# Optimization experiments

Hardware: AMD Instinct MI355X
Metric: run time of the kernel (lower is better)

Reference implementation:

```python
"""Bidirectional hybrid encoder trunk: DEPTH layers, each
  x += 1/2 * SwiGLU(RMSNorm(x))                     (macaron half-step FFN #1)
  h  = RMSNorm(x); u = h @ W_in                       (one combined input projection,
       columns partitioned among GQA / short-conv / MLA / RG-LRU head groups + 4 branch gates)
  branch A: GQA (8 q heads, 2 kv heads) with QK-RMSNorm and 2-D axial rotary, 128-query blocks
  branch B: gated short conv  B * conv3(C * x), centred depthwise width-3 conv
  branch C: MLA (low-rank q / kv latents, decoupled shared rotary key), QK-RMSNorm, 2-D axial rotary
  branch D: Griffin recurrent block: gelu(gate) * (RG-LRU_fwd + RG-LRU_bwd)(conv4(x))
  each branch (width 512) -> D_MODEL via its own slice of W_branch, merged by per-channel
  sigmoid gates from h, summed, then x += merged @ W_out
  x += 1/2 * SwiGLU(RMSNorm(x))                     (macaron half-step FFN #2)
Input x: (BATCH, SEQ, D_MODEL) float32. Output: (BATCH, SEQ, D_MODEL).
"""
import jax, jax.numpy as jnp
from jax import lax
import numpy as np

D_MODEL = 1024
BATCH = 2
SEQ = 16384
DEPTH = 4

GRID_W = 64
Q_BLOCK = 128
ROPE_THETA = 10000.0
EPS = 1e-6
D_FF = 2816
GQA_HEADS = 8
GQA_KV_HEADS = 2
GQA_HEAD_DIM = 64
SC_WIDTH = 512
SC_KERNEL = 3
MLA_HEADS = 8
MLA_Q_LORA = 384
MLA_KV_LORA = 256
MLA_NOPE = 64
MLA_ROPE = 32
MLA_V = 64
LRU_WIDTH = 512
LRU_BLOCKS = 8
LRU_BLOCK_W = LRU_WIDTH // LRU_BLOCKS
LRU_CONV = 4
LRU_C = 8.0
N_BRANCH = 4
BRANCH_W = 512
IN_SIZES = (
    GQA_HEADS * GQA_HEAD_DIM,
    GQA_KV_HEADS * GQA_HEAD_DIM,
    GQA_KV_HEADS * GQA_HEAD_DIM,
    3 * SC_WIDTH,
    MLA_Q_LORA,
    MLA_KV_LORA,
    MLA_ROPE,
    2 * LRU_WIDTH,
    N_BRANCH * D_MODEL,
)
IN_TOTAL = sum(IN_SIZES)


def rmsnorm(x, g):
    xf = x.astype(jnp.float32)
    y = xf * lax.rsqrt(jnp.mean(xf * xf, axis=-1, keepdims=True) + EPS)
    return (y * g.astype(jnp.float32)).astype(x.dtype)


def swiglu_ffn(x, g, wi, wo):
    gate, up = jnp.split(rmsnorm(x, g) @ wi, 2, axis=-1)
    return (jax.nn.silu(gate) * up) @ wo


def rope_angles(pos, dim):
    inv = ROPE_THETA ** (-jnp.arange(0, dim, 2, dtype=jnp.float32) / dim)
    return pos[:, None] * inv[None, :]


def apply_rope_1d(x, ang):
    cos = jnp.cos(ang)[None, :, None, :].astype(x.dtype)
    sin = jnp.sin(ang)[None, :, None, :].astype(x.dtype)
    x1, x2 = jnp.split(x, 2, axis=-1)
    return jnp.concatenate([x1 * cos - x2 * sin, x2 * cos + x1 * sin], axis=-1)


def apply_axial_rope(x, ang_row, ang_col):
    half = x.shape[-1] // 2
    return jnp.concatenate([apply_rope_1d(x[..., :half], ang_row),
                            apply_rope_1d(x[..., half:], ang_col)], axis=-1)


def block_attention(q, k, v):
    b, hk, g, s, d = q.shape
    nb = s // Q_BLOCK
    qb = jnp.moveaxis(q.reshape(b, hk, g, nb, Q_BLOCK, d), 3, 0)
    scale = d ** -0.5

    def one_block(qi):
        sc = jnp.einsum('bkgqd,bksd->bkgqs', qi, k).astype(jnp.float32) * scale
        p = jax.nn.softmax(sc, axis=-1).astype(v.dtype)
        return jnp.einsum('bkgqs,bksv->bkgqv', p, v)

    o = lax.map(one_block, qb)
    return jnp.moveaxis(o, 0, 3).reshape(b, hk, g, s, v.shape[-1])


def dwconv(x, w, bias, left):
    width = w.shape[0]
    s = x.shape[1]
    xp = jnp.pad(x, ((0, 0), (left, width - 1 - left), (0, 0)))
    out = bias
    for tap in range(width):
        out = out + w[tap] * xp[:, tap:tap + s]
    return out


def gqa_mixer(q, k, v, qn, kn, ang_r, ang_c):
    b, s, _ = q.shape
    grp = GQA_HEADS // GQA_KV_HEADS
    q = q.reshape(b, s, GQA_HEADS, GQA_HEAD_DIM)
    k = k.reshape(b, s, GQA_KV_HEADS, GQA_HEAD_DIM)
    v = v.reshape(b, s, GQA_KV_HEADS, GQA_HEAD_DIM)
    q = apply_axial_rope(rmsnorm(q, qn), ang_r, ang_c)
    k = apply_axial_rope(rmsnorm(k, kn), ang_r, ang_c)
    qh = q.reshape(b, s, GQA_KV_HEADS, grp, GQA_HEAD_DIM).transpose(0, 2, 3, 1, 4)
    o = block_attention(qh, k.transpose(0, 2, 1, 3), v.transpose(0, 2, 1, 3))
    return o.transpose(0, 3, 1, 2, 4).reshape(b, s, GQA_HEADS * GQA_HEAD_DIM)


def shortconv_mixer(u, w, bias):
    bg, cg, xs = jnp.split(u, 3, axis=-1)
    return bg * dwconv(cg * xs, w, bias, left=SC_KERNEL // 2)


def mla_mixer(q_lat, kv_lat, k_rope, qa_norm, wq_up, kva_norm, wkv_up, qn, kn, ang_r, ang_c):
    b, s, _ = q_lat.shape
    q = (rmsnorm(q_lat, qa_norm) @ wq_up).reshape(b, s, MLA_HEADS, MLA_NOPE + MLA_ROPE)
    kv = (rmsnorm(kv_lat, kva_norm) @ wkv_up).reshape(b, s, MLA_HEADS, MLA_NOPE + MLA_V)
    k_nope, v = kv[..., :MLA_NOPE], kv[..., MLA_NOPE:]
    k_r = jnp.broadcast_to(k_rope[:, :, None, :], (b, s, MLA_HEADS, MLA_ROPE))
    k = jnp.concatenate([k_nope, k_r], axis=-1)
    q = rmsnorm(q, qn)
    k = rmsnorm(k, kn)
    q = jnp.concatenate([q[..., :MLA_NOPE], apply_axial_rope(q[..., MLA_NOPE:], ang_r, ang_c)], axis=-1)
    k = jnp.concatenate([k[..., :MLA_NOPE], apply_axial_rope(k[..., MLA_NOPE:], ang_r, ang_c)], axis=-1)
    qh = q.transpose(0, 2, 1, 3)[:, :, None]
    o = block_attention(qh, k.transpose(0, 2, 1, 3), v.transpose(0, 2, 1, 3))
    return o[:, :, 0].transpose(0, 2, 1, 3).reshape(b, s, MLA_HEADS * MLA_V)


def linear_scan(a, bval):
    def combine(left, right):
        a1, b1 = left
        a2, b2 = right
        return a1 * a2, a2 * b1 + b2
    return lax.associative_scan(combine, (a, bval), axis=1)[1]


def rglru_direction(xc, wa, ba, wx, bx, lam, reverse):
    b, s, w = xc.shape
    xh = xc.reshape(b, s, LRU_BLOCKS, LRU_BLOCK_W)
    r = jax.nn.sigmoid(jnp.einsum('bsnc,ncd->bsnd', xh, wa).reshape(b, s, w) + ba)
    i = jax.nn.sigmoid(jnp.einsum('bsnc,ncd->bsnd', xh, wx).reshape(b, s, w) + bx)
    log_a = -LRU_C * r * jax.nn.softplus(-lam)
    a = jnp.exp(log_a)
    mult = jnp.sqrt(-jnp.expm1(2.0 * log_a))
    bval = mult * (i * xc)
    if reverse:
        return jnp.flip(linear_scan(jnp.flip(a, 1), jnp.flip(bval, 1)), 1)
    return linear_scan(a, bval)


def rglru_mixer(u, conv_w, conv_b, wa, ba, wx, bx, lam):
    gate, xb = jnp.split(u, 2, axis=-1)
    xc = dwconv(xb, conv_w, conv_b, left=LRU_CONV // 2)
    h = (rglru_direction(xc, wa[0], ba[0], wx[0], bx[0], lam[0], False)
         + rglru_direction(xc, wa[1], ba[1], wx[1], bx[1], lam[1], True))
    return jax.nn.gelu(gate) * h


def setup_inputs(seed: int = 0) -> dict:
    key = jax.random.key(seed)
    ks = iter(jax.random.split(key, 32))
    L, D = DEPTH, D_MODEL
    f32 = jnp.float32

    def nrm(shape, fan_in):
        return jax.random.normal(next(ks), shape, f32) * fan_in ** -0.5

    def gain(shape):
        return 1.0 + 0.05 * jax.random.normal(next(ks), shape, f32)

    def bias(shape, scale=0.02):
        return scale * jax.random.normal(next(ks), shape, f32)

    def lru_lambda(shape):
        a0 = jax.random.uniform(next(ks), shape, f32, minval=0.9, maxval=0.999)
        a_base = a0 ** (1.0 / LRU_C)
        return jnp.log(a_base) - jnp.log1p(-a_base)

    return {
        "x": jax.random.normal(next(ks), (BATCH, SEQ, D), f32),
        "ffn1_norm": gain((L, D)),
        "ffn1_wi": nrm((L, D, 2 * D_FF), D),
        "ffn1_wo": nrm((L, D_FF, D), D_FF),
        "mix_norm": gain((L, D)),
        "w_in": nrm((L, D, IN_TOTAL), D),
        "gqa_q_norm": gain((L, GQA_HEAD_DIM)),
        "gqa_k_norm": gain((L, GQA_HEAD_DIM)),
        "sc_conv_w": nrm((L, SC_KERNEL, SC_WIDTH), SC_KERNEL),
        "sc_conv_b": bias((L, SC_WIDTH)),
        "mla_qa_norm": gain((L, MLA_Q_LORA)),
        "mla_wq_up": nrm((L, MLA_Q_LORA, MLA_HEADS * (MLA_NOPE + MLA_ROPE)), MLA_Q_LORA),
        "mla_kva_norm": gain((L, MLA_KV_LORA)),
        "mla_wkv_up": nrm((L, MLA_KV_LORA, MLA_HEADS * (MLA_NOPE + MLA_V)), MLA_KV_LORA),
        "mla_q_norm": gain((L, MLA_NOPE + MLA_ROPE)),
        "mla_k_norm": gain((L, MLA_NOPE + MLA_ROPE)),
        "lru_conv_w": nrm((L, LRU_CONV, LRU_WIDTH), LRU_CONV),
        "lru_conv_b": bias((L, LRU_WIDTH)),
        "lru_wa": nrm((L, 2, LRU_BLOCKS, LRU_BLOCK_W, LRU_BLOCK_W), LRU_BLOCK_W),
        "lru_ba": bias((L, 2, LRU_WIDTH), 0.1),
        "lru_wx": nrm((L, 2, LRU_BLOCKS, LRU_BLOCK_W, LRU_BLOCK_W), LRU_BLOCK_W),
        "lru_bx": bias((L, 2, LRU_WIDTH), 0.1),
        "lru_lambda": lru_lambda((L, 2, LRU_WIDTH)),
        "w_branch": nrm((L, N_BRANCH, BRANCH_W, D), BRANCH_W),
        "w_out": nrm((L, D, D), D),
        "ffn2_norm": gain((L, D)),
        "ffn2_wi": nrm((L, D, 2 * D_FF), D),
        "ffn2_wo": nrm((L, D_FF, D), D_FF),
    }


def reference(x, ffn1_norm, ffn1_wi, ffn1_wo, mix_norm, w_in, gqa_q_norm, gqa_k_norm,
              sc_conv_w, sc_conv_b, mla_qa_norm, mla_wq_up, mla_kva_norm, mla_wkv_up,
              mla_q_norm, mla_k_norm, lru_conv_w, lru_conv_b, lru_wa, lru_ba, lru_wx,
              lru_bx, lru_lambda, w_branch, w_out, ffn2_norm, ffn2_wi, ffn2_wo):
    b, s, d = x.shape
    rows = s // GRID_W
    row_pos = jnp.repeat(jnp.arange(rows, dtype=jnp.float32), GRID_W)
    col_pos = jnp.tile(jnp.arange(GRID_W, dtype=jnp.float32), rows)
    gqa_ang_r = rope_angles(row_pos, GQA_HEAD_DIM // 2)
    gqa_ang_c = rope_angles(col_pos, GQA_HEAD_DIM // 2)
    mla_ang_r = rope_angles(row_pos, MLA_ROPE // 2)
    mla_ang_c = rope_angles(col_pos, MLA_ROPE // 2)
    split_idx = np.cumsum(IN_SIZES)[:-1].tolist()

    for l in range(DEPTH):
        x = x + 0.5 * swiglu_ffn(x, ffn1_norm[l], ffn1_wi[l], ffn1_wo[l])

        h = rmsnorm(x, mix_norm[l])
        (a_q, a_k, a_v, sc_u, c_qlat, c_kvlat, c_krope, lru_u, gate_lin) = jnp.split(
            h @ w_in[l], split_idx, axis=-1)
        o_a = gqa_mixer(a_q, a_k, a_v, gqa_q_norm[l], gqa_k_norm[l], gqa_ang_r, gqa_ang_c)
        o_b = shortconv_mixer(sc_u, sc_conv_w[l], sc_conv_b[l])
        o_c = mla_mixer(c_qlat, c_kvlat, c_krope, mla_qa_norm[l], mla_wq_up[l],
                        mla_kva_norm[l], mla_wkv_up[l], mla_q_norm[l], mla_k_norm[l],
                        mla_ang_r, mla_ang_c)
        o_d = rglru_mixer(lru_u, lru_conv_w[l], lru_conv_b[l], lru_wa[l], lru_ba[l],
                          lru_wx[l], lru_bx[l], lru_lambda[l])
        branches = jnp.stack([o_a, o_b, o_c, o_d], axis=2)
        y = jnp.einsum('bsnc,ncd->bsnd', branches, w_branch[l])
        g = jax.nn.sigmoid(gate_lin.reshape(b, s, N_BRANCH, d))
        merged = jnp.sum(g * y, axis=2)
        x = x + merged @ w_out[l]

        x = x + 0.5 * swiglu_ffn(x, ffn2_norm[l], ffn2_wi[l], ffn2_wo[l])
    return x
```

## Files before the change

kernel.hip:

```cpp
#include <hip/hip_runtime.h>
#include <hip/hip_bf16.h>
#include <hip/hip_cooperative_groups.h>
#include <cstdio>
namespace cg = cooperative_groups;

typedef unsigned short u16;
using bf16x8 = __attribute__((ext_vector_type(8))) short;
using f32x4 = __attribute__((ext_vector_type(4))) float;
using f32x16 = __attribute__((ext_vector_type(16))) float;
typedef __bf16 bf16x2_t __attribute__((ext_vector_type(2)));
typedef float f32x2_t __attribute__((ext_vector_type(2)));
#define DI __device__ __forceinline__

constexpr int T_ = 32768, S_ = 16384, DM = 1024, DFF = 2816, NL = 4;
constexpr int UW = 4096;
constexpr int UQ = 0, UK = 512, UV = 640, USC = 768, UQLAT = 2304, UKVLAT = 2688, ULRU = 2944, UKROPE = 3968;
constexpr int NTHR = 512;
constexpr int MAXGRID = 256;

constexpr size_t O_WI1 = 0;
constexpr size_t O_WO1 = O_WI1 + (size_t)5632 * 1024;
constexpr size_t O_WIN = O_WO1 + (size_t)1024 * 2816;
constexpr size_t O_WQUP = O_WIN + (size_t)8192 * 1024;
constexpr size_t O_WKVUP = O_WQUP + (size_t)768 * 384;
// ... 4 lines not shown
constexpr size_t W_ELEMS = O_WO2 + (size_t)1024 * 2816;

constexpr size_t AL(size_t x) { return (x + 255) & ~(size_t)255; }
constexpr size_t B_WB = 0;
constexpr size_t B_H = AL(B_WB + W_ELEMS * 2);
constexpr size_t B_U = AL(B_H + (size_t)T_ * 1024 * 2);
constexpr size_t B_R = AL(B_U + (size_t)T_ * UW * 2);
constexpr size_t B_QM = B_R;
constexpr size_t B_KVM = AL(B_QM + (size_t)T_ * 768 * 2);
constexpr size_t B_VTM = AL(B_KVM + (size_t)T_ * 1024 * 2);
constexpr size_t B_VTG = AL(B_VTM + (size_t)T_ * 512 * 2);
constexpr size_t B_MERGED = B_R;
constexpr size_t B_SCR = AL(B_MERGED + (size_t)T_ * 1024 * 2);
constexpr size_t SCR_PER_BLOCK = (size_t)NTHR * 192 * 4;
constexpr size_t B_REND1 = AL(B_VTG + (size_t)T_ * 128 * 2);
constexpr size_t B_REND2 = AL(B_SCR + SCR_PER_BLOCK * MAXGRID);
constexpr size_t B_SMALL = (B_REND1 > B_REND2 ? B_REND1 : B_REND2);
constexpr size_t B_TABG_R = B_SMALL;
constexpr size_t B_TABG_C = AL(B_TABG_R + 256 * 16 * 8);
constexpr size_t B_TABM_R = AL(B_TABG_C + 64 * 16 * 8);
constexpr size_t B_TABM_C = AL(B_TABM_R + 256 * 8 * 8);
constexpr size_t B_SUMM = AL(B_TABM_C + 64 * 8 * 8);
constexpr size_t B_CARRY = AL(B_SUMM + (size_t)2 * 2 * 256 * 512 * 8);
constexpr size_t B_BAR = AL(B_CARRY + (size_t)2 * 2 * 256 * 512 * 4);
constexpr size_t BAR_BYTES = 3456 * 4;
constexpr size_t B_END = AL(B_BAR + BAR_BYTES);

struct Params {
  const float* in[28];
  float* out;
  char* ws;
};

typedef const __attribute__((address_space(4))) Params CParams;

DI u16 f2bf(float x) { unsigned u = __float_as_uint(x); u += 0x7fffu + ((u >> 16) & 1u); return (u16)(u >> 16); }
DI float bf2f(u16 b) { return __uint_as_float(((unsigned)b) << 16); }
DI unsigned pack2(float a, float b) { f32x2_t v = {a, b}; bf16x2_t r = __builtin_convertvector(v, bf16x2_t); return __builtin_bit_cast(unsigned, r); }
DI float lo2f(unsigned p) { return __uint_as_float(p << 16); }
DI float hi2f(unsigned p) { return __uint_as_float(p & 0xffff0000u); }
DI float shx(float v, int o, int lane) { return __int_as_float(__builtin_amdgcn_ds_bpermute((lane ^ o) << 2, __float_as_int(v))); }
DI float wave_sum(float v, int lane) {
#pragma unroll
  for (int o = 32; o >= 1; o >>= 1) v += shx(v, o, lane);
  return v;
}
typedef unsigned v2u_t __attribute__((ext_vector_type(2)));
DI float wsum_dpp(float v) {
  v += __int_as_float(__builtin_amdgcn_update_dpp(0, __float_as_int(v), 0xB1, 0xF, 0xF, true));
  v += __int_as_float(__builtin_amdgcn_update_dpp(0, __float_as_int(v), 0x4E, 0xF, 0xF, true));
  v += __int_as_float(__builtin_amdgcn_update_dpp(0, __float_as_int(v), 0x141, 0xF, 0xF, true));
  v += __int_as_float(__builtin_amdgcn_update_dpp(0, __float_as_int(v), 0x140, 0xF, 0xF, true));
  v2u_t a = __builtin_amdgcn_permlane16_swap(__float_as_uint(v), __float_as_uint(v), false, false);
  v = __uint_as_float(a[0]) + __uint_as_float(a[1]);
  v2u_t b = __builtin_amdgcn_permlane32_swap(__float_as_uint(v), __float_as_uint(v), false, false);
  return __uint_as_float(b[0]) + __uint_as_float(b[1]);
}
DI float xor16_(float y, int lane) {
  v2u_t a = __builtin_amdgcn_permlane16_swap(__float_as_uint(y), __float_as_uint(y), false, false);
  return (lane & 16) ? __uint_as_float(a[0]) : __uint_as_float(a[1]);
}
DI float xor4_(float y) {
  float t = __int_as_float(__builtin_amdgcn_update_dpp(0, __float_as_int(y), 0x141, 0xF, 0xF, true));
  return __int_as_float(__builtin_amdgcn_update_dpp(0, __float_as_int(t), 0x1B, 0xF, 0xF, true));
}
DI float rcp_(float x) { return __builtin_amdgcn_rcpf(x); }
DI float sigmoidf_(float x) { return rcp_(1.f + __expf(-x)); }
DI float softplus_neg(float lm) {
  float e = __expf(-lm);
  return (e < 0.03f) ? e * (1.f - e * (0.5f - e * (1.f / 3.f - 0.25f * e))) : __logf(1.f + e);
}
DI float one_minus_exp(float z) {
  return (z > -0.25f) ? -z * (1.f + z * (0.5f + z * (1.f / 6.f + z * (1.f / 24.f + z * (1.f / 120.f))))) : 1.f - __expf(z);
}
DI float tanh_(float y) { return 1.f - 2.f * rcp_(1.f + __expf(2.f * y)); }
DI int tid_() { int t = threadIdx.x; asm volatile("" : "+v"(t)); return t; }
DI int permkey(int k) { return (k & ~12) | ((k & 4) << 1) | ((k & 8) >> 1); }

constexpr int BM = 256, BK = 64, HALF = 128, HT = HALF * BK;
DI int lds_byte(int r, int c) {
  int st = (r >> 4) * 2 + (c >> 5), rr = r & 15, cc = c & 31, ob = rr * 64 + cc * 2;
  return st * 1024 + (ob ^ (((ob >> 9) & 1) << 5));
}
DI void stage_rc(int b, int& R, int& C) {
  int st = b / 1024, sb = b % 1024, swz = sb ^ (((sb >> 9) & 1) << 5);
  R = (st >> 1) * 16 + swz / 64; C = (st & 1) * 32 + (swz % 64) / 2;
}

typedef f32x4 acc_t[4][4];
constexpr int BN = 128;

template <bool LOWREG = false, class Epi>
DI void gemm_tile(const u16* __restrict__ A, int lda, const u16* __restrict__ Bt, int ldb, int K, int brow, int bcol, Epi epi,
               bool preloaded = false, bool hasNext = false, int nbrow = 0, int nbcol = 0) {
  const int tid = tid_();
  extern __shared__ __attribute__((aligned(16))) char smem[];
  u16* shm = (u16*)smem;
#define SA(b, h) (shm + ((b) * 3 + (h)) * HT)
#define SB(b) (shm + ((b) * 3 + 2) * HT)
#define STAGE(P, BASE, LD, br, kt, O0, O1) do { const u16* _gb = (BASE) + (size_t)(br) * (LD) + (size_t)(kt) * BK; \
    __builtin_amdgcn_global_load_lds((const unsigned*)(_gb + (O0)), (__attribute__((address_space(3))) unsigned*)((char*)(P) + tid * 16), 16, 0, 0); \
    __builtin_amdgcn_global_load_lds((const unsigned*)(_gb + (O1)), (__attribute__((address_space(3))) unsigned*)((char*)(P) + tid * 16 + 8192), 16, 0, 0); } while (0)
#define STAGEA(P, br, kt) STAGE(P, A, lda, br, kt, oA0, oA1)
#define STAGEB(P, br, kt) STAGE(P, Bt, ldb, br, kt, oB0, oB1)
#define STAGE_ALL(bufi, kt) do { STAGEA(SA(bufi, 0), brow, kt); STAGEA(SA(bufi, 1), brow + HALF, kt); STAGEB(SB(bufi), bcol, kt); } while (0)
#define STAGE_NEXT(bufi, kt) do { STAGEA(SA(bufi, 0), nbrow, kt); STAGEA(SA(bufi, 1), nbrow + HALF, kt); STAGEB(SB(bufi), nbcol, kt); } while (0)
#define WAIT_V(n) asm volatile("s_waitcnt vmcnt(" #n ")" ::: "memory")
#define BAR __builtin_amdgcn_s_barrier()

  if (!preloaded) {
    asm volatile("s_waitcnt vmcnt(0)" ::: "memory");
    __syncthreads();
  }
  const int wid = tid >> 6, lane = tid & 63, wr = wid >> 1, wc = wid & 1, fr = lane & 15, fq = lane >> 4;
  acc_t acc;
#pragma unroll
  for (int m = 0; m < 4; ++m)
#pragma unroll
    for (int n = 0; n < 4; ++n) acc[m][n] = f32x4{0.f, 0.f, 0.f, 0.f};
  const int nt = K / BK;
  unsigned oA0, oA1, oB0, oB1;
  { int _r, _c; stage_rc(tid * 16, _r, _c); oA0 = _r * lda + _c; oB0 = _r * ldb + _c;
    stage_rc(tid * 16 + 8192, _r, _c); oA1 = _r * lda + _c; oB1 = _r * ldb + _c; }
  if (!preloaded) {
    STAGE_ALL(0, 0);
    if (nt > 1) STAGE_ALL(1, 1);
  }
  int b = 0;
  if (LOWREG) {
#pragma unroll 1
    for (int t = 0; t < nt; ++t) {
      if (t + 1 < nt) WAIT_V(6); else WAIT_V(0);
      BAR;
      if (t + 2 < nt) { const int b2 = (b == 0) ? 2 : b - 1; STAGE_ALL(b2, t + 2); }
      const char* pa = (const char*)SA(b, wr >> 1);
      const char* pb = (const char*)SB(b);
#pragma unroll
      for (int k = 0; k < 2; ++k) {
        bf16x8 At[4], Bf[4];
#pragma unroll
        for (int m = 0; m < 4; ++m) At[m] = *reinterpret_cast<const bf16x8*>(pa + lds_byte((wr & 1) * 64 + m * 16 + fr, k * 32 + fq * 8));
#pragma unroll
        for (int n = 0; n < 4; ++n) Bf[n] = *reinterpret_cast<const bf16x8*>(pb + lds_byte(wc * 64 + n * 16 + fr, k * 32 + fq * 8));
#pragma unroll
        for (int m = 0; m < 4; ++m)
#pragma unroll
          for (int n = 0; n < 4; ++n) acc[m][n] = __builtin_amdgcn_mfma_f32_16x16x32_bf16(Bf[n], At[m], acc[m][n], 0, 0, 0);
        __builtin_amdgcn_sched_barrier(0);
      }
      b = (b == 2) ? 0 : b + 1;
    }
  } else {
    const int grp = wid >> 2;
    if (!preloaded) {
      if (nt > 1) WAIT_V(6); else WAIT_V(0);
      __syncthreads();
    }
    if (grp == 1) BAR;
#pragma unroll 1
    for (int t = 0; t < nt; ++t) {
      const char* pa = (const char*)SA(b, wr >> 1);
      const char* pb = (const char*)SB(b);
      bf16x8 At[4][2], Bf[4][2];
#pragma unroll
      for (int m = 0; m < 4; ++m)
#pragma unroll
        for (int k = 0; k < 2; ++k) At[m][k] = *reinterpret_cast<const bf16x8*>(pa + lds_byte((wr & 1) * 64 + m * 16 + fr, k * 32 + fq * 8));
#pragma unroll
      for (int n = 0; n < 4; ++n)
#pragma unroll
        for (int k = 0; k < 2; ++k) Bf[n][k] = *reinterpret_cast<const bf16x8*>(pb + lds_byte(wc * 64 + n * 16 + fr, k * 32 + fq * 8));
      if (t + 2 < nt) { const int b2 = (b == 0) ? 2 : b - 1; STAGE_ALL(b2, t + 2); WAIT_V(6); } else { WAIT_V(0); }
      asm volatile("s_waitcnt lgkmcnt(0)" ::: "memory");
      __builtin_amdgcn_sched_barrier(0);
      BAR;
      __builtin_amdgcn_sched_barrier(0);
      const bool fillB = hasNext && grp == 1 && t == nt - 1;
      if (fillB) { STAGE_NEXT(0, 0); STAGE_NEXT(1, 1); }
      __builtin_amdgcn_s_setprio(1);
#pragma unroll
      for (int k = 0; k < 2; ++k)
#pragma unroll
        for (int m = 0; m < 4; ++m)
#pragma unroll
          for (int n = 0; n < 4; ++n) acc[m][n] = __builtin_amdgcn_mfma_f32_16x16x32_bf16(Bf[n][k], At[m][k], acc[m][n], 0, 0, 0);
      __builtin_amdgcn_s_setprio(0);
      if (fillB) WAIT_V(0);
      __builtin_amdgcn_sched_barrier(0);
      BAR;
      __builtin_amdgcn_sched_barrier(0);
      b = (b == 2) ? 0 : b + 1;
    }
    if (hasNext && grp == 0) { STAGE_NEXT(0, 0); STAGE_NEXT(1, 1); }
    epi(acc, brow, bcol);
    if (grp == 0) { if (hasNext) WAIT_V(0); BAR; }
  }
  if (LOWREG) epi(acc, brow, bcol);
#undef SA
#undef SB
}

#define EPI_IDS const int tid = tid_(); const int wid = tid >> 6, lane = tid & 63, wr = wid >> 1, wc = wid & 1, fr = lane & 15, fq = lane >> 4; (void)wr; (void)wc; (void)fr; (void)fq;

struct EpiStoreBf16 {
  u16* out; int ld;
  DI void operator()(acc_t& acc, int brow, int bcol) const {
    EPI_IDS
#pragma unroll
    for (int m = 0; m < 4; ++m)
#pragma unroll
      for (int n = 0; n < 4; ++n) {
        int row = brow + wr * 64 + m * 16 + fr, col = bcol + wc * 64 + n * 16 + fq * 4;
        uint2 v = {pack2(acc[m][n][0], acc[m][n][1]), pack2(acc[m][n][2], acc[m][n][3])};
        *(uint2*)(out + (unsigned)(row * ld + col)) = v;
      }
  }
};
struct EpiSwiglu {
  u16* out;
  DI void operator()(acc_t& acc, int brow, int bcol) const {
    EPI_IDS
    const int cb = (bcol >> 7) * 64 + wc * 32;
#pragma unroll
    for (int m = 0; m < 4; ++m)
#pragma unroll
      for (int n = 0; n < 2; ++n) {
        int row = brow + wr * 64 + m * 16 + fr, col = cb + n * 16 + fq * 4;
        float r[4];
#pragma unroll
        for (int j = 0; j < 4; ++j) { float g = acc[m][n][j], u = acc[m][n + 2][j]; r[j] = g * sigmoidf_(g) * u; }
        uint2 v = {pack2(r[0], r[1]), pack2(r[2], r[3])};
        *(uint2*)(out + (unsigned)(row * DFF + col)) = v;
      }
  }
};
struct EpiResid {
  float* x; float c;
  DI void operator()(acc_t& acc, int brow, int bcol) const {
    EPI_IDS
    f32x4 v[16];
#pragma unroll
    for (int m = 0; m < 4; ++m)
#pragma unroll
      for (int n = 0; n < 4; ++n) {
        const int row = brow + wr * 64 + m * 16 + fr, col = bcol + wc * 64 + n * 16 + fq * 4;
        v[m * 4 + n] = *(const f32x4*)(x + (unsigned)(row * DM + col));
      }
    asm volatile("" : "+v"(v[0]), "+v"(v[1]), "+v"(v[2]), "+v"(v[3]), "+v"(v[4]), "+v"(v[5]), "+v"(v[6]), "+v"(v[7]));
    asm volatile("" : "+v"(v[8]), "+v"(v[9]), "+v"(v[10]), "+v"(v[11]), "+v"(v[12]), "+v"(v[13]), "+v"(v[14]), "+v"(v[15]));
#pragma unroll
    for (int m = 0; m < 4; ++m)
#pragma unroll
      for (int n = 0; n < 4; ++n) {
        const int row = brow + wr * 64 + m * 16 + fr, col = bcol + wc * 64 + n * 16 + fq * 4;
        f32x4 w = v[m * 4 + n];
        w[0] += c * acc[m][n][0]; w[1] += c * acc[m][n][1]; w[2] += c * acc[m][n][2]; w[3] += c * acc[m][n][3];
        *(f32x4*)(x + (unsigned)(row * DM + col)) = w;
      }
  }
};
struct EpiGateReg {
  unsigned* gp;
  DI void operator()(acc_t& acc, int brow, int bcol) const {
    int e = 0;
#pragma unroll
    for (int m = 0; m < 4; ++m)
#pragma unroll
      for (int n = 0; n < 4; ++n)
#pragma unroll
        for (int j = 0; j < 4; j += 2) { gp[e] = pack2(sigmoidf_(acc[m][n][j]), sigmoidf_(acc[m][n][j + 1])); ++e; }
  }
};
struct EpiMergeReg {
  const unsigned* gp; unsigned* macc;
  DI void operator()(acc_t& acc, int brow, int bcol) const {
    int e = 0;
#pragma unroll
    for (int m = 0; m < 4; ++m)
#pragma unroll
      for (int n = 0; n < 4; ++n)
#pragma unroll
        for (int j = 0; j < 4; j += 2) {
          macc[e] = pack2(lo2f(macc[e]) + lo2f(gp[e]) * acc[m][n][j], hi2f(macc[e]) + hi2f(gp[e]) * acc[m][n][j + 1]);
          ++e;
        }
  }
};

DI void tile_map(int tile, int nM, int nN, int& pm, int& pn) {
  const int WGM = 8;
  int nig = WGM * nN, gid = tile / nig, fm = gid * WGM, gsz = min(nM - fm, WGM);
  pm = fm + ((tile % nig) % gsz); pn = (tile % nig) / gsz;
}

DI int map_col(int mode, int np) {
  if (mode == 0) return np;
  if (mode == 1) { int tile = np >> 7, wc = (np >> 6) & 1, half = (np >> 5) & 1, c = np & 31; return half * DFF + tile * 64 + wc * 32 + c; }
  if (np < 2944) return np;
  if (np < 3968) return np + 32;
  if (np < 4000) return np - 1024;
  if (np < 4096) return -1;
  return np - 96;
}
DI void conv_tile(const float* __restrict__ src, u16* __restrict__ dst, int K, int Nsrc, int mode, int tile) {
  const int tid = tid_();
  extern __shared__ __attribute__((aligned(16))) char smem[];
  float* ts = (float*)smem;
  const int nkt = K / 128;
  const int nt_ = tile / nkt, kt = tile % nkt;
  const int n0 = nt_ * 32, k0 = kt * 128;
  const int ns = map_col(mode, n0);
  __syncthreads();
  {
    int n = tid & 31, k = tid >> 5;
    float v[8];
#pragma unroll
    for (int p = 0; p < 8; ++p) v[p] = (ns >= 0) ? src[(size_t)(k0 + k + 16 * p) * Nsrc + ns + n] : 0.f;
#pragma unroll
    for (int p = 0; p < 8; ++p) ts[(k + 16 * p) * 33 + n] = v[p];
  }
  __syncthreads();
  {
    int n = tid >> 4, kc = (tid & 15) * 8;
    uint4 v;
    v.x = pack2(ts[(kc + 0) * 33 + n], ts[(kc + 1) * 33 + n]);
    v.y = pack2(ts[(kc + 2) * 33 + n], ts[(kc + 3) * 33 + n]);
    v.z = pack2(ts[(kc + 4) * 33 + n], ts[(kc + 5) * 33 + n]);
    v.w = pack2(ts[(kc + 6) * 33 + n], ts[(kc + 7) * 33 + n]);
    *(uint4*)(dst + (size_t)(n0 + n) * K + k0 + kc) = v;
  }
}
DI void phase_convert(CParams& p, int layer) {
  u16* wb = (u16*)(p.ws + B_WB);
  for (int item = blockIdx.x;; item += gridDim.x) {
    int t = item;
    const float* src; u16* dst; int K, Nsrc, Ndst, mode;
#define JOB(SRC, DST, K_, NSRC_, NDST_, MODE_) { int cnt = ((NDST_) / 32) * ((K_) / 128); if (t < cnt) { src = (SRC); dst = (DST); K = (K_); Nsrc = (NSRC_); Ndst = (NDST_); mode = (MODE_); goto found; } t -= cnt; }
    JOB(p.in[2] + (size_t)layer * 1024 * 5632, wb + O_WI1, 1024, 5632, 5632, 1)
    JOB(p.in[3] + (size_t)layer * 2816 * 1024, wb + O_WO1, 2816, 1024, 1024, 0)
    JOB(p.in[5] + (size_t)layer * 1024 * 8096, wb + O_WIN, 1024, 8096, 8192, 2)
    JOB(p.in[11] + (size_t)layer * 384 * 768, wb + O_WQUP, 384, 768, 768, 0)
    JOB(p.in[13] + (size_t)layer * 256 * 1024, wb + O_WKVUP, 256, 1024, 1024, 0)
    JOB(p.in[23] + (size_t)(layer * 4 + 0) * 512 * 1024, wb + O_WBR + (size_t)0 * 1024 * 512, 512, 1024, 1024, 0)
    JOB(p.in[23] + (size_t)(layer * 4 + 1) * 512 * 1024, wb + O_WBR + (size_t)1 * 1024 * 512, 512, 1024, 1024, 0)
    JOB(p.in[23] + (size_t)(layer * 4 + 2) * 512 * 1024, wb + O_WBR + (size_t)2 * 1024 * 512, 512, 1024, 1024, 0)
    JOB(p.in[23] + (size_t)(layer * 4 + 3) * 512 * 1024, wb + O_WBR + (size_t)3 * 1024 * 512, 512, 1024, 1024, 0)
    JOB(p.in[24] + (size_t)layer * 1024 * 1024, wb + O_WOUT, 1024, 1024, 1024, 0)
    JOB(p.in[26] + (size_t)layer * 1024 * 5632, wb + O_WI2, 1024, 5632, 5632, 1)
// ... 142 lines not shown
      for (int k = 0; k < 6; ++k) ur[UQLAT + lane + 64 * k] = f2bf(xq[k] * rs * qanr[k]);
      float rs2 = rsqrtf(ss[11] * (1.f / 256.f) + 1e-6f);
#pragma unroll
      for (int k = 0; k < 4; ++k) ur[UKVLAT + lane + 64 * k] = f2bf(xk[k] * rs2 * kvanr[k]);
    }
    {
      const int c0 = lane * 8;
      float accv[8];
#pragma unroll
      for (int e = 0; e < 8; ++e) accv[e] = scbr[e];
#pragma unroll
      for (int k = 0; k < 3; ++k) {
        const unsigned cgs[4] = {d.cg[k].x, d.cg[k].y, d.cg[k].z, d.cg[k].w}; const unsigned xss[4] = {d.xs[k].x, d.xs[k].y, d.xs[k].z, d.xs[k].w};
#pragma unroll
        for (int e = 0; e < 4; ++e) {
          accv[2 * e] += scwr[k][2 * e] * (lo2f(cgs[e]) * lo2f(xss[e]));
          accv[2 * e + 1] += scwr[k][2 * e + 1] * (hi2f(cgs[e]) * hi2f(xss[e]));
        }
      }
      const uint4 bg = d.bg;
      uint4 o;
      o.x = pack2(lo2f(bg.x) * accv[0], hi2f(bg.x) * accv[1]);
      o.y = pack2(lo2f(bg.y) * accv[2], hi2f(bg.y) * accv[3]);
      o.z = pack2(lo2f(bg.z) * accv[4], hi2f(bg.z) * accv[5]);
      o.w = pack2(lo2f(bg.w) * accv[6], hi2f(bg.w) * accv[7]);
      *(uint4*)(ur + USC + c0) = o;
    }
  }
  {
    u16* ls = (u16*)smem;
    int tok = tid >> 3, ch = tid & 7;
    const u16* src = u + (size_t)(tb + tok) * UW + UV + ch * 16;
    uint4 a = *(const uint4*)src, c = *(const uint4*)(src + 8);
    const unsigned w[8] = {a.x, a.y, a.z, a.w, c.x, c.y, c.z, c.w};
    int pt = permkey(tok);
#pragma unroll
    for (int e = 0; e < 8; ++e) {
      ls[(ch * 16 + 2 * e) * 72 + pt] = (u16)(w[e] & 0xffff);
      ls[(ch * 16 + 2 * e + 1) * 72 + pt] = (u16)(w[e] >> 16);
    }
    __syncthreads();
    u16* vtg = (u16*)(p.ws + B_VTG);
#pragma unroll
    for (int k = 0; k < 2; ++k) {
      int idx = tid + 512 * k, row = idx >> 3, c8 = idx & 7;
      uint4 v = *(const uint4*)(ls + row * 72 + c8 * 8);
      *(uint4*)(vtg + ((size_t)(b * 2 + (row >> 6)) * 64 + (row & 63)) * S_ + sb + c8 * 8) = v;
    }
  }
}

DI void lru_phase(CParams& p, int layer, int pass, int bid, int nblk, unsigned* qctr = nullptr, volatile unsigned __attribute__((address_space(3)))* qslot = nullptr) {
  const int tid = tid_();
  extern __shared__ __attribute__((aligned(16))) char smem[];
  u16* xcb = (u16*)smem;
  float* xcf = (float*)(smem + 64 * 72 * 2);
  float* G = xcf + 64 * 64;
  float2* part = (float2*)(G + 4 * 64 * 64);
  u16* u = (u16*)(p.ws + B_U);
  const float* cw = p.in[16] + layer * 4 * 512; const float* cb = p.in[17] + layer * 512;
  const float* lam = p.in[22] + (size_t)layer * 2 * 512;
  const int wid = tid >> 6, lane = tid & 63;
  const int mi = wid >> 1, dh = wid & 1, r = lane & 31, hh = lane >> 5, mdir = mi >> 1;
  const int ctok = tid >> 3, ccg = (tid & 7) * 8;
  const int ec = tid & 63;
  const int sdir = tid >> 8, ssub = (tid >> 6) & 3;
  int nbPrev = -1;
  bf16x8 wf[4]; float bs = 0.f, sp0 = 0.f, sp1 = 0.f;
  float cwr[4][8], cbr[8];
  const int qcls = (bid >> 3) & 7;
#pragma unroll 1
  for (int item = bid;; item += nblk) {
    if (qctr) {
      if (tid == 0) *qslot = atomicAdd(qctr + qcls, 1u);
      __syncthreads();
      const unsigned tk = *qslot;
      if (tk >= 512u) break;
      item = (int)tk * 8 + qcls;
    } else if (item >= 4096) break;
    const int nb = item & 7, j = (item >> 3) & 255, b = item >> 11;
    const int c0 = nb * 64, s0 = j * 64;
    if (nb != nbPrev) {
      nbPrev = nb;
      const float* W = ((mi & 1) ? p.in[20] : p.in[18]) + ((size_t)((layer * 2 + mdir) * 8 + nb)) * 64 * 64;
      const float* bias = ((mi & 1) ? p.in[21] : p.in[19]) + (size_t)(layer * 2 + mdir) * 512 + c0;
#pragma unroll
      for (int ks = 0; ks < 4; ++ks) {
        unsigned bw[4];
#pragma unroll
        for (int jj = 0; jj < 4; ++jj) {
          float w0 = W[(16 * ks + 8 * hh + 2 * jj) * 64 + 32 * dh + r];
          float w1 = W[(16 * ks + 8 * hh + 2 * jj + 1) * 64 + 32 * dh + r];
          bw[jj] = pack2(w0, w1);
        }
        uint4 bq = {bw[0], bw[1], bw[2], bw[3]};
        wf[ks] = __builtin_bit_cast(bf16x8, bq);
      }
      bs = bias[32 * dh + r];
      sp0 = softplus_neg(lam[c0 + ec]); sp1 = softplus_neg(lam[512 + c0 + ec]);
#pragma unroll
      for (int e = 0; e < 8; ++e) {
        cbr[e] = cb[c0 + ccg + e];
#pragma unroll
        for (int k = 0; k < 4; ++k) cwr[k][e] = cw[k * 512 + c0 + ccg + e];
      }
    }
    __syncthreads();
    {
      float a[8];
#pragma unroll
      for (int e = 0; e < 8; ++e) a[e] = cbr[e];
#pragma unroll
      for (int k = 0; k < 4; ++k) {
        int s2 = s0 + ctok + k - 2;
        if (s2 >= 0 && s2 < S_) {
          uint4 xv = *(const uint4*)(u + (size_t)(b * S_ + s2) * UW + ULRU + 512 + c0 + ccg);
          const unsigned w[4] = {xv.x, xv.y, xv.z, xv.w};
#pragma unroll
          for (int e = 0; e < 4; ++e) {
            a[2 * e] += cwr[k][2 * e] * lo2f(w[e]);
            a[2 * e + 1] += cwr[k][2 * e + 1] * hi2f(w[e]);
          }
        }
      }
#pragma unroll
      for (int e = 0; e < 8; ++e) xcf[ctok * 64 + ccg + e] = a[e];
      uint4 o = {pack2(a[0], a[1]), pack2(a[2], a[3]), pack2(a[4], a[5]), pack2(a[6], a[7])};
      *(uint4*)(xcb + ctok * 72 + ccg) = o;
    }
    u16* gp = u + (size_t)(b * S_ + s0 + ctok) * UW + ULRU + c0 + ccg;
    uint4 gv = {0, 0, 0, 0};
    if (pass == 3) gv = *(const uint4*)gp;
    __syncthreads();
    {
      f32x16 acc0, acc1;
#pragma unroll
      for (int i = 0; i < 16; ++i) { acc0[i] = 0.f; acc1[i] = 0.f; }
#pragma unroll
      for (int ks = 0; ks < 4; ++ks) {
        bf16x8 a0 = *(const bf16x8*)(xcb + (r)*72 + 16 * ks + 8 * hh);
        bf16x8 a1 = *(const bf16x8*)(xcb + (32 + r) * 72 + 16 * ks + 8 * hh);
        acc0 = __builtin_amdgcn_mfma_f32_32x32x16_bf16(a0, wf[ks], acc0, 0, 0, 0);
        acc1 = __builtin_amdgcn_mfma_f32_32x32x16_bf16(a1, wf[ks], acc1, 0, 0, 0);
      }
#pragma unroll
      for (int i = 0; i < 16; ++i) {
        int row = (i & 3) + 8 * (i >> 2) + 4 * hh;
        G[(mi * 64 + row) * 64 + 32 * dh + r] = sigmoidf_(acc0[i] + bs);
        G[(mi * 64 + 32 + row) * 64 + 32 * dh + r] = sigmoidf_(acc1[i] + bs);
      }
    }
    __syncthreads();
    {
#pragma unroll
      for (int k = 0; k < 16; ++k) {
        const int dir = k >> 3, tok = (tid >> 6) + 8 * (k & 7);
        const float sp = dir ? sp1 : sp0;
        float rr = G[((2 * dir) * 64 + tok) * 64 + ec], ii = G[((2 * dir + 1) * 64 + tok) * 64 + ec];
        float la = -8.f * rr * sp;
        float av = __expf(la);
        float mult = __builtin_amdgcn_sqrtf(one_minus_exp(2.f * la));
        G[((2 * dir) * 64 + tok) * 64 + ec] = av;
        G[((2 * dir + 1) * 64 + tok) * 64 + ec] = mult * ii * xcf[tok * 64 + ec];
      }
    }
    __syncthreads();
    {
      float* Ga = G + (2 * sdir) * 4096; float* Gb = G + (2 * sdir + 1) * 4096;
      const int tb = ssub * 16;
      float hv = 0.f, P = 1.f;
#pragma unroll
      for (int k = 0; k < 16; ++k) { int t = tb + (sdir ? 15 - k : k); float a = Ga[t * 64 + ec]; hv = a * hv + Gb[t * 64 + ec]; P *= a; }
      part[(sdir * 4 + ssub) * 64 + ec] = make_float2(P, hv);
      __syncthreads();
      const size_t sidx = ((size_t)((b * 2 + sdir) * 256 + j)) * 512 + c0 + ec;
      if (pass == 1) {
        if (ssub == 0) {
          float Pt = 1.f, ht = 0.f;
#pragma unroll
          for (int q = 0; q < 4; ++q) { float2 pq = part[(sdir * 4 + (sdir ? 3 - q : q)) * 64 + ec]; ht = pq.x * ht + pq.y; Pt *= pq.x; }
          ((float2*)(p.ws + B_SUMM))[sidx] = make_float2(Pt, ht);
        }
      } else {
        float cin = ((const float*)(p.ws + B_CARRY))[sidx];
#pragma unroll
        for (int q = 0; q < 3; ++q) {
          const int sq = sdir ? 3 - q : q;
          const bool before = sdir ? (sq > ssub) : (sq < ssub);
          float2 pq = part[(sdir * 4 + sq) * 64 + ec];
          if (before) cin = pq.x * cin + pq.y;
        }
        hv = cin;
#pragma unroll
        for (int k = 0; k < 16; ++k) { int t = tb + (sdir ? 15 - k : k); float a = Ga[t * 64 + ec]; hv = a * hv + Gb[t * 64 + ec]; Gb[t * 64 + ec] = hv; }
      }
    }
    if (pass == 3) {
      __syncthreads();
      const unsigned w[4] = {gv.x, gv.y, gv.z, gv.w};
      float o[8];
#pragma unroll
      for (int e = 0; e < 8; ++e) {
        float g = (e & 1) ? hi2f(w[e >> 1]) : lo2f(w[e >> 1]);
        float ge = 0.5f * g * (1.f + tanh_(0.7978845608028654f * (g + 0.044715f * g * g * g)));
        o[e] = ge * (G[(1 * 64 + ctok) * 64 + ccg + e] + G[(3 * 64 + ctok) * 64 + ccg + e]);
      }
      uint4 ov = {pack2(o[0], o[1]), pack2(o[2], o[3]), pack2(o[4], o[5]), pack2(o[6], o[7])};
      *(uint4*)gp = ov;
    }
  }
}
DI void lru_carry(CParams& p, int blk) {
  const int tid = tid_();
  int id = blk * NTHR + tid;
  int c = id & 511, dir = (id >> 9) & 1, b = id >> 10;
  const float2* __restrict__ sm = (const float2*)(p.ws + B_SUMM) + (size_t)(b * 2 + dir) * 256 * 512 + c;
  float* __restrict__ cr = (float*)(p.ws + B_CARRY) + (size_t)(b * 2 + dir) * 256 * 512 + c;
  float cin = 0.f;
#pragma unroll 1
  for (int k0 = 0; k0 < 256; k0 += 32) {
    float2 ab[32];
#pragma unroll
    for (int i = 0; i < 32; ++i) { const int j = dir ? 255 - (k0 + i) : (k0 + i); ab[i] = sm[(size_t)j * 512]; }
#pragma unroll
    for (int i = 0; i < 32; ++i) {
      const int j = dir ? 255 - (k0 + i) : (k0 + i);
      cr[(size_t)j * 512] = cin;
      cin = ab[i].x * cin + ab[i].y;
    }
  }
}

template <int D>
DI void attn_tile(const u16* __restrict__ Qp, int ldq, const u16* __restrict__ Kp, int ldk, const u16* __restrict__ Vt,
                  u16* __restrict__ Op, int ldo, int q0, float cs, float mc) {
  const int tid = tid_();
  extern __shared__ __attribute__((aligned(16))) char smem[];
  constexpr int KS = D * 2 + 16, VS = 144, KB = 64 * KS, VB = 64 * VS, BUF = KB + VB;
  constexpr int NKS = D / 16, CPR = D / 8;
  constexpr int NIT = S_ / 64;
  const int wid = tid >> 6, lane = tid & 63, r = lane & 31, hh = lane >> 5, grp = wid >> 2;
  __syncthreads();
  bf16x8 qf[NKS];
  {
    const u16* qr = Qp + (size_t)(q0 + wid * 32 + r) * ldq + 8 * hh;
#pragma unroll
    for (int ks = 0; ks < NKS; ++ks) qf[ks] = *(const bf16x8*)(qr + 16 * ks);
  }
  f32x16 o0, o1, s0, s1;
#pragma unroll
  for (int i = 0; i < 16; ++i) { o0[i] = 0.f; o1[i] = 0.f; }
  float lsum0 = 0.f, lsum1 = 0.f;
  uint4 kr0, kr1, vr;
  const int vrow = tid >> 3, vch = tid & 7;
  int krow0, kch0, krow1 = 0, kch1 = 0;
  if (D == 64) { krow0 = tid >> 3; kch0 = tid & 7; }
  else { krow0 = tid / CPR; kch0 = tid % CPR; int i2 = tid + 512; krow1 = i2 / CPR; kch1 = i2 % CPR; }
  const bool k2 = (D == 96) && (tid < 256);
  kr1 = uint4{0, 0, 0, 0};
#define LOADT(key0) do { kr0 = *(const uint4*)(Kp + (size_t)((key0) + krow0) * ldk + kch0 * 8); \
    if (k2) kr1 = *(const uint4*)(Kp + (size_t)((key0) + krow1) * ldk + kch1 * 8); \
    vr = *(const uint4*)(Vt + (size_t)vrow * S_ + (key0) + vch * 8); } while (0)
#define STORET(bufi) do { char* bb = smem + (bufi) * BUF; *(uint4*)(bb + krow0 * KS + kch0 * 16) = kr0; \
    if (k2) *(uint4*)(bb + krow1 * KS + kch1 * 16) = kr1; \
    *(uint4*)(bb + KB + vrow * VS + vch * 16) = vr; } while (0)
#define LOADKF(bufi) do { const char* kb_ = smem + (bufi) * BUF + r * KS + 16 * hh; \
    _Pragma("unroll") for (int ks = 0; ks < NKS; ++ks) { kf0[ks] = *(const bf16x8*)(kb_ + 32 * ks); kf1[ks] = *(const bf16x8*)(kb_ + 32 * KS + 32 * ks); } } while (0)
#define SMMA() do { const f32x16 z_ = {0.f, 0.f, 0.f, 0.f, 0.f, 0.f, 0.f, 0.f, 0.f, 0.f, 0.f, 0.f, 0.f, 0.f, 0.f, 0.f}; \
    s0 = __builtin_amdgcn_mfma_f32_32x32x16_bf16(kf0[0], qf[0], z_, 0, 0, 0); \
    s1 = __builtin_amdgcn_mfma_f32_32x32x16_bf16(kf1[0], qf[0], z_, 0, 0, 0); \
    _Pragma("unroll") for (int ks = 1; ks < NKS; ++ks) { s0 = __builtin_amdgcn_mfma_f32_32x32x16_bf16(kf0[ks], qf[ks], s0, 0, 0, 0); \
      s1 = __builtin_amdgcn_mfma_f32_32x32x16_bf16(kf1[ks], qf[ks], s1, 0, 0, 0); } } while (0)
#define BARX do { __builtin_amdgcn_sched_barrier(0); asm volatile("s_waitcnt lgkmcnt(0)" ::: "memory"); __builtin_amdgcn_s_barrier(); __builtin_amdgcn_sched_barrier(0); } while (0)
  bf16x8 kf0[NKS], kf1[NKS];
  LOADT(0); STORET(0);
  LOADT(64); STORET(1);
  __syncthreads();
  LOADT(128);
  LOADKF(0);
  SMMA();
  if (grp == 1) BARX;
#pragma unroll 1
  for (int it = 0; it < NIT; ++it) {
    bf16x8 pf[2][2];
    if (mc != 0.f) {
#pragma unroll
      for (int i = 0; i < 16; ++i) { s0[i] -= mc; s1[i] -= mc; }
    }
#pragma unroll
    for (int i = 0; i < 16; ++i) {
      s0[i] = __builtin_amdgcn_exp2f(s0[i]); s1[i] = __builtin_amdgcn_exp2f(s1[i]);
      lsum0 += s0[i]; lsum1 += s1[i];
    }
#pragma unroll
    for (int st = 0; st < 2; ++st) {
      uint4 a = {pack2(s0[8 * st], s0[8 * st + 1]), pack2(s0[8 * st + 2], s0[8 * st + 3]), pack2(s0[8 * st + 4], s0[8 * st + 5]), pack2(s0[8 * st + 6], s0[8 * st + 7])};
      uint4 c = {pack2(s1[8 * st], s1[8 * st + 1]), pack2(s1[8 * st + 2], s1[8 * st + 3]), pack2(s1[8 * st + 4], s1[8 * st + 5]), pack2(s1[8 * st + 6], s1[8 * st + 7])};
      pf[0][st] = __builtin_bit_cast(bf16x8, a); pf[1][st] = __builtin_bit_cast(bf16x8, c);
    }
    if (it + 2 < NIT) STORET((it + 2) & 3);
    if (it + 3 < NIT) LOADT((it + 3) * 64);
    if (it + 1 < NIT) LOADKF((it + 1) & 3);
    BARX;
    __builtin_amdgcn_s_setprio(1);
    {
      const char* vb = smem + (it & 3) * BUF + KB + r * VS + 16 * hh;
      bf16x8 v0[2], v1[2];
#pragma unroll
      for (int q = 0; q < 2; ++q) { v0[q] = *(const bf16x8*)(vb + 32 * q); v1[q] = *(const bf16x8*)(vb + 32 * VS + 32 * q); }
      if (it + 1 < NIT) SMMA();
#pragma unroll
      for (int q = 0; q < 2; ++q) {
        o0 = __builtin_amdgcn_mfma_f32_32x32x16_bf16(v0[q], pf[0][q], o0, 0, 0, 0);
        o1 = __builtin_amdgcn_mfma_f32_32x32x16_bf16(v1[q], pf[0][q], o1, 0, 0, 0);
      }
#pragma unroll
      for (int q = 0; q < 2; ++q) { v0[q] = *(const bf16x8*)(vb + 64 + 32 * q); v1[q] = *(const bf16x8*)(vb + 32 * VS + 64 + 32 * q); }
#pragma unroll
      for (int q = 0; q < 2; ++q) {
        o0 = __builtin_amdgcn_mfma_f32_32x32x16_bf16(v0[q], pf[1][q], o0, 0, 0, 0);
        o1 = __builtin_amdgcn_mfma_f32_32x32x16_bf16(v1[q], pf[1][q], o1, 0, 0, 0);
      }
    }
    __builtin_amdgcn_s_setprio(0);
    BARX;
  }
  if (grp == 0) BARX;
#undef LOADT
#undef STORET
#undef LOADKF
#undef SMMA
#undef BARX
  float lsum = lsum0 + lsum1;
  lsum += shx(lsum, 32, lane);
  const float inv = rcp_(lsum);
  u16* orow = Op + (size_t)(q0 + wid * 32 + r) * ldo;
#pragma unroll
  for (int g = 0; g < 4; ++g) {
    uint2 a = {pack2(o0[4 * g] * inv, o0[4 * g + 1] * inv), pack2(o0[4 * g + 2] * inv, o0[4 * g + 3] * inv)};
    uint2 c = {pack2(o1[4 * g] * inv, o1[4 * g + 1] * inv), pack2(o1[4 * g + 2] * inv, o1[4 * g + 3] * inv)};
    *(uint2*)(orow + 8 * g + 4 * hh) = a;
    *(uint2*)(orow + 32 + 8 * g + 4 * hh) = c;
  }
}

DI float gain_absmax(const float* g, int n) {
  float m = 0.f;
// ... 302 lines not shown
```

Measured before the change: 21.27 ms.

## Fuse RG-LRU gate transform into scan registers and simplify GEMM next-tile staging

In the RG-LRU scan kernel, the pass that turned gate pre-activations into decay a and input b and wrote them back to LDS is merged into the per-thread scan. Each thread now computes its 16 timesteps' a/b directly into registers, which removes a __syncthreads and an LDS write-and-reread round trip. In the GEMM main loop, the staging of the next tile's first buffers that one wave group did during the last iteration moves to after the loop, done by all waves, and the initial wait/sync now always runs. This drops the overlap of next-tile loads with the final MFMAs and adds a sync even when the data was preloaded.

```diff
diff --git a/kernel.hip b/kernel.hip
--- a/kernel.hip
+++ b/kernel.hip
@@ -180,10 +180,8 @@
     }
   } else {
     const int grp = wid >> 2;
-    if (!preloaded) {
-      if (nt > 1) WAIT_V(6); else WAIT_V(0);
-      __syncthreads();
-    }
+    if (nt > 1 && !preloaded) WAIT_V(6); else WAIT_V(0);
+    __syncthreads();
     if (grp == 1) BAR;
 #pragma unroll 1
     for (int t = 0; t < nt; ++t) {
@@ -203,8 +201,6 @@
       __builtin_amdgcn_sched_barrier(0);
       BAR;
       __builtin_amdgcn_sched_barrier(0);
-      const bool fillB = hasNext && grp == 1 && t == nt - 1;
-      if (fillB) { STAGE_NEXT(0, 0); STAGE_NEXT(1, 1); }
       __builtin_amdgcn_s_setprio(1);
 #pragma unroll
       for (int k = 0; k < 2; ++k)
@@ -213,15 +209,17 @@
 #pragma unroll
           for (int n = 0; n < 4; ++n) acc[m][n] = __builtin_amdgcn_mfma_f32_16x16x32_bf16(Bf[n][k], At[m][k], acc[m][n], 0, 0, 0);
       __builtin_amdgcn_s_setprio(0);
-      if (fillB) WAIT_V(0);
       __builtin_amdgcn_sched_barrier(0);
       BAR;
       __builtin_amdgcn_sched_barrier(0);
       b = (b == 2) ? 0 : b + 1;
     }
-    if (hasNext && grp == 0) { STAGE_NEXT(0, 0); STAGE_NEXT(1, 1); }
+    if (hasNext) {
+      STAGE_NEXT(0, 0);
+      if (nt > 1) STAGE_NEXT(1, 1);
+    }
     epi(acc, brow, bcol);
-    if (grp == 0) { if (hasNext) WAIT_V(0); BAR; }
+    if (grp == 0) BAR;
   }
   if (LOWREG) epi(acc, brow, bcol);
 #undef SA
@@ -670,25 +668,21 @@
     }
     __syncthreads();
     {
+      const float* Ga = G + (2 * sdir) * 4096; float* Gb = G + (2 * sdir + 1) * 4096;
+      const int tb = ssub * 16;
+      const float sp = sdir ? sp1 : sp0;
+      float av[16], bv[16];
 #pragma unroll
       for (int k = 0; k < 16; ++k) {
-        const int dir = k >> 3, tok = (tid >> 6) + 8 * (k & 7);
-        const float sp = dir ? sp1 : sp0;
-        float rr = G[((2 * dir) * 64 + tok) * 64 + ec], ii = G[((2 * dir + 1) * 64 + tok) * 64 + ec];
-        float la = -8.f * rr * sp;
-        float av = __expf(la);
-        float mult = __builtin_amdgcn_sqrtf(one_minus_exp(2.f * la));
-        G[((2 * dir) * 64 + tok) * 64 + ec] = av;
-        G[((2 * dir + 1) * 64 + tok) * 64 + ec] = mult * ii * xcf[tok * 64 + ec];
-      }
-    }
-    __syncthreads();
-    {
-      float* Ga = G + (2 * sdir) * 4096; float* Gb = G + (2 * sdir + 1) * 4096;
-      const int tb = ssub * 16;
+        const int t = tb + (sdir ? 15 - k : k);
+        const float rr = Ga[t * 64 + ec], ii = Gb[t * 64 + ec];
+        const float la = -8.f * rr * sp;
+        av[k] = __expf(la);
+        bv[k] = __builtin_amdgcn_sqrtf(one_minus_exp(2.f * la)) * ii * xcf[t * 64 + ec];
+      }
       float hv = 0.f, P = 1.f;
 #pragma unroll
-      for (int k = 0; k < 16; ++k) { int t = tb + (sdir ? 15 - k : k); float a = Ga[t * 64 + ec]; hv = a * hv + Gb[t * 64 + ec]; P *= a; }
+      for (int k = 0; k < 16; ++k) { hv = av[k] * hv + bv[k]; P *= av[k]; }
       part[(sdir * 4 + ssub) * 64 + ec] = make_float2(P, hv);
       __syncthreads();
       const size_t sidx = ((size_t)((b * 2 + sdir) * 256 + j)) * 512 + c0 + ec;
@@ -710,7 +704,7 @@
         }
         hv = cin;
 #pragma unroll
-        for (int k = 0; k < 16; ++k) { int t = tb + (sdir ? 15 - k : k); float a = Ga[t * 64 + ec]; hv = a * hv + Gb[t * 64 + ec]; Gb[t * 64 + ec] = hv; }
+        for (int k = 0; k < 16; ++k) { const int t = tb + (sdir ? 15 - k : k); hv = av[k] * hv + bv[k]; Gb[t * 64 + ec] = hv; }
       }
     }
     if (pass == 3) {
```

Measured after the change: 21.10 ms. About the same (-0.8%).
